# Kernel optimization log

Measured on AMD Instinct MI355X. Metric: run time of the kernel, lower is better.

The kernel has to match this reference:

```python
import math
import jax
import jax.numpy as jnp
from jax import lax

D_MODEL = 2048
BATCH = 4
SEQ = 8192
DEPTH = 2

GRID_W = 64
CTX_LEN = 256
HEAD_DIM = 128
ROPE_THETA = 10000.0

WA_HEADS = 8
WA_KV_HEADS = 2
WINDOW = 128
WA_BLOCK = 128

DF_HEADS = 8
DF_QK_DIM = 64
DF_V_DIM = 2 * DF_QK_DIM
DF_Q_BLOCK = 128

DN_HEADS = 8
DN_DK = 128
DN_DV = 128
DN_CONV = 3
DN_CHUNK = 64

D_FF = 5632
FFN_CONV = 3

LN_EPS = 1e-6
RMS_EPS = 1e-6
DEEPNORM_ALPHA = (2 * DEPTH) ** 0.25
DEEPNORM_BETA = (8 * DEPTH) ** -0.25

WA_Q = WA_HEADS * HEAD_DIM
WA_KV = WA_KV_HEADS * HEAD_DIM
DF_QK = DF_HEADS * 2 * DF_QK_DIM
DF_V = DF_HEADS * DF_V_DIM
DN_QK = DN_HEADS * DN_DK
DN_V = DN_HEADS * DN_DV
DN_QKV = 2 * DN_QK + DN_V
IN_SPLITS = (WA_Q, WA_KV, WA_KV, DF_QK, DF_QK, DF_V, DN_QKV, DN_V, 2 * DN_HEADS, 2 * DN_HEADS, 3 * D_MODEL)
IN_WIDTH = sum(IN_SPLITS)

f32 = jnp.float32


def layer_norm(x, g=None, b=None):
    xf = x.astype(f32)
    mu = jnp.mean(xf, axis=-1, keepdims=True)
    var = jnp.mean(jnp.square(xf - mu), axis=-1, keepdims=True)
    y = (xf - mu) * lax.rsqrt(var + LN_EPS)
    if g is not None:
        y = y * g.astype(f32) + b.astype(f32)
    return y.astype(x.dtype)


def rms_norm(x, w):
    xf = x.astype(f32)
    return xf * lax.rsqrt(jnp.mean(jnp.square(xf), axis=-1, keepdims=True) + RMS_EPS) * w.astype(f32)


def l2_normalize(x):
    return x * lax.rsqrt(jnp.sum(jnp.square(x), axis=-1, keepdims=True) + 1e-6)


def ada_ln(x, shift, scale):
    return layer_norm(x) * (1 + scale[:, None]) + shift[:, None]


def dwconv_centred(x, w, b=None):
    k = w.shape[0]
    pad = k // 2
    n = x.shape[1]
    xp = jnp.pad(x, ((0, 0), (pad, pad), (0, 0)))
    y = xp[:, 0:n] * w[0]
    for i in range(1, k):
        y = y + xp[:, i:i + n] * w[i]
    return y if b is None else y + b


def axial_rope_tables(n, dim):
    rows = n // GRID_W
    row = jnp.repeat(jnp.arange(rows, dtype=f32), GRID_W)
    col = jnp.tile(jnp.arange(GRID_W, dtype=f32), rows)
    axis_dim = dim // 2
    inv_freq = ROPE_THETA ** (-jnp.arange(0, axis_dim, 2, dtype=f32) / axis_dim)
    ang_r = row[:, None] * inv_freq[None]
    ang_c = col[:, None] * inv_freq[None]
    ang = jnp.concatenate([ang_r, ang_r, ang_c, ang_c], axis=-1)
    return jnp.cos(ang), jnp.sin(ang)


def apply_axial_rope(x, cos, sin):
    x1, x2, x3, x4 = jnp.split(x.astype(f32), 4, axis=-1)
    rot = jnp.concatenate([-x2, x1, -x4, x3], axis=-1)
    return (x.astype(f32) * cos[:, None, :] + rot * sin[:, None, :]).astype(x.dtype)


def _in_split(p):
    offs, acc = [], 0
    for w in IN_SPLITS[:-1]:
        acc += w
        offs.append(acc)
    return jnp.split(p, offs, axis=-1)


def window_sink_attention(q, k, v, ck, cv, sink):
    bsz, n, h, d = q.shape
    g = h // WA_KV_HEADS
    nb = n // WA_BLOCK
    scale = d ** -0.5
    qb = q.reshape(bsz, nb, WA_BLOCK, WA_KV_HEADS, g, d)

    def band(t):
        tp = jnp.pad(t, ((0, 0), (WA_BLOCK, WA_BLOCK), (0, 0), (0, 0)))
        tp = tp.reshape(bsz, nb + 2, WA_BLOCK, WA_KV_HEADS, d)
        return jnp.concatenate([tp[:, :-2], tp[:, 1:-1], tp[:, 2:]], axis=2)

    kb, vb = band(k), band(v)
    s_loc = jnp.einsum('bnqkgd,bnjkd->bnkgqj', qb, kb).astype(f32) * scale
    qpos = jnp.arange(nb)[:, None] * WA_BLOCK + jnp.arange(WA_BLOCK)[None]
    kpos = jnp.arange(nb)[:, None] * WA_BLOCK - WA_BLOCK + jnp.arange(3 * WA_BLOCK)[None]
    kp = kpos[:, None, :]
    valid = (kp >= 0) & (kp < n) & (jnp.abs(kp - qpos[:, :, None]) <= WINDOW)
    s_loc = jnp.where(valid[None, :, None, None], s_loc, -jnp.inf)
    s_ctx = jnp.einsum('bnqkgd,bjkd->bnkgqj', qb, ck).astype(f32) * scale
    sink_b = sink.astype(f32).reshape(WA_KV_HEADS, g)[None, None, :, :, None, None]
    m = jnp.maximum(jnp.maximum(s_loc.max(-1, keepdims=True), s_ctx.max(-1, keepdims=True)), sink_b)
    p_loc = jnp.exp(s_loc - m)
    p_ctx = jnp.exp(s_ctx - m)
    inv_den = 1.0 / (p_loc.sum(-1, keepdims=True) + p_ctx.sum(-1, keepdims=True) + jnp.exp(sink_b - m))
    o = (jnp.einsum('bnkgqj,bnjkd->bnqkgd', p_loc * inv_den, vb.astype(f32))
         + jnp.einsum('bnkgqj,bjkd->bnqkgd', p_ctx * inv_den, cv.astype(f32)))
    return o.reshape(bsz, n, h * d)


def ctx_sink_attention(q, k, v, sink):
    bsz, L, h, d = q.shape
    g = h // WA_KV_HEADS
    qg = q.reshape(bsz, L, WA_KV_HEADS, g, d)
    s = jnp.einsum('bqkgd,bjkd->bkgqj', qg, k).astype(f32) * d ** -0.5
    sink_b = sink.astype(f32).reshape(WA_KV_HEADS, g)[None, :, :, None, None]
    m = jnp.maximum(s.max(-1, keepdims=True), sink_b)
    p = jnp.exp(s - m)
    p = p / (p.sum(-1, keepdims=True) + jnp.exp(sink_b - m))
    return jnp.einsum('bkgqj,bjkd->bqkgd', p, v.astype(f32)).reshape(bsz, L, h * d)


def diff_attend(q1, q2, k1, k2, v, lam):
    scale = q1.shape[-1] ** -0.5
    s1 = jnp.einsum('bqhd,bkhd->bhqk', q1, k1).astype(f32) * scale
    s2 = jnp.einsum('bqhd,bkhd->bhqk', q2, k2).astype(f32) * scale
    w = jax.nn.softmax(s1, axis=-1) - lam * jax.nn.softmax(s2, axis=-1)
    return jnp.einsum('bhqk,bkhd->bqhd', w, v.astype(f32))


def diff_attention_blocks(q1, q2, k1, k2, v, lam):
    bsz, n, h, dq = q1.shape
    nb = n // DF_Q_BLOCK

    def blocks(t):
        return jnp.moveaxis(t.reshape(bsz, nb, DF_Q_BLOCK, h, dq), 1, 0)

    o = lax.map(lambda qq: diff_attend(qq[0], qq[1], k1, k2, v, lam), (blocks(q1), blocks(q2)))
    return jnp.moveaxis(o, 0, 1).reshape(bsz, n, h, v.shape[-1])


def diff_post(o, subln, lam_init):
    bsz, n = o.shape[:2]
    return (rms_norm(o, subln) * (1.0 - lam_init)).reshape(bsz, n, DF_V)


def gdn_prep(qkv, conv_w):
    qkv = jax.nn.silu(dwconv_centred(qkv, conv_w)).astype(f32)
    q, k, v = jnp.split(qkv, [DN_QK, 2 * DN_QK], axis=-1)
    bsz, n = q.shape[:2]
    q = l2_normalize(q.reshape(bsz, n, DN_HEADS, DN_DK)) * DN_DK ** -0.5
    k = l2_normalize(k.reshape(bsz, n, DN_HEADS, DN_DK))
    v = v.reshape(bsz, n, DN_HEADS, DN_DV)
    return q, k, v


def gdn_gates(a, b, a_log, dt_bias):
    bsz, n = a.shape[:2]
    a = a.astype(f32).reshape(bsz, n, 2, DN_HEADS)
    b = b.astype(f32).reshape(bsz, n, 2, DN_HEADS)
    g = -jnp.exp(a_log.astype(f32)) * jax.nn.softplus(a + dt_bias.astype(f32))
    return g, jax.nn.sigmoid(b)


def gated_delta_chunked(q, k, v, g, beta, s0, want_out):
    bsz, n, h, dk = k.shape
    dv = v.shape[-1]
    c = DN_CHUNK
    nc = n // c

    def chunks(t):
        return jnp.moveaxis(t.reshape((bsz, nc, c) + t.shape[2:]), 2, 3)

    qc, kc, vc, gc, bc = chunks(q), chunks(k), chunks(v), chunks(g), chunks(beta)
    gcum = jnp.cumsum(gc, axis=-1)
    tril = jnp.tril(jnp.ones((c, c), bool))
    tril_strict = jnp.tril(jnp.ones((c, c), bool), -1)
    decay = jnp.where(tril, jnp.exp(jnp.minimum(gcum[..., :, None] - gcum[..., None, :], 0.0)), 0.0)
    kb = kc * bc[..., None]
    m_low = jnp.where(tril_strict, jnp.einsum('bnhid,bnhjd->bnhij', kb, kc) * decay, 0.0)
    a_mat = m_low + jnp.eye(c, dtype=f32)
    rhs = jnp.concatenate([vc * bc[..., None], kb * jnp.exp(gcum)[..., None]], axis=-1)
    sol = lax.linalg.triangular_solve(a_mat, rhs, left_side=True, lower=True, unit_diagonal=True)
    u, w = sol[..., :dv], sol[..., dv:]
    kdec = kc * jnp.exp(gcum[..., -1:] - gcum)[..., None]
    glast = jnp.exp(gcum[..., -1])
    xs = (u, w, kdec, glast)
    if want_out:
        attn = jnp.einsum('bnhid,bnhjd->bnhij', qc, kc) * decay
        qg = qc * jnp.exp(gcum)[..., None]
        xs = xs + (attn, qg)
    xs = tuple(jnp.moveaxis(t, 1, 0) for t in xs)

    def step(s, inp):
        u_i, w_i, kdec_i, gl_i = inp[:4]
        v_new = u_i - jnp.einsum('bhcd,bhde->bhce', w_i, s)
        s_new = s * gl_i[..., None, None] + jnp.einsum('bhcd,bhce->bhde', kdec_i, v_new)
        o_i = None
        if want_out:
            attn_i, qg_i = inp[4:]
            o_i = jnp.einsum('bhcd,bhde->bhce', qg_i, s) + jnp.einsum('bhij,bhje->bhie', attn_i, v_new)
        return s_new, o_i

    s_final, o = lax.scan(step, s0, xs)
    if not want_out:
        return None, s_final
    o = jnp.moveaxis(jnp.moveaxis(o, 0, 1), 2, 3).reshape(bsz, n, h, dv)
    return o, s_final


def gdn_bidirectional(q, k, v, g, beta, s0, want_out):
    o_f, s_f = gated_delta_chunked(q, k, v, g[:, :, 0], beta[:, :, 0], s0[0], want_out)
    flip = lambda t: jnp.flip(t, axis=1)
    o_b, s_b = gated_delta_chunked(flip(q), flip(k), flip(v), flip(g[:, :, 1]), flip(beta[:, :, 1]), s0[1], want_out)
    o = o_f + flip(o_b) if want_out else None
    return o, (s_f, s_b)


def gdn_output(o, z, w):
    bsz, n = z.shape[:2]
    zf = z.astype(f32).reshape(bsz, n, DN_HEADS, DN_DV)
    return (rms_norm(o, w) * jax.nn.silu(zf)).reshape(bsz, n, DN_V)


def merge_branches(ya, yb, yc, gates, w_pa, w_pb, w_pc, w_o):
    dt = w_o.dtype
    ga, gb, gc = jnp.split(jax.nn.sigmoid(gates.astype(f32)), 3, axis=-1)
    m = ga * (ya.astype(dt) @ w_pa) + gb * (yb.astype(dt) @ w_pb) + gc * (yc.astype(dt) @ w_pc)
    return m.astype(dt) @ w_o

# ... rest of the reference not shown
```

## Files before the change

kernel.hip:

```cpp
#include <hip/hip_runtime.h>
#include <cstdio>
#include <cstdint>
#include <cmath>
namespace pg8 {
#define PG8_LAS __attribute__((address_space(3)))
typedef unsigned short bf16_t;
typedef short bf16x8 __attribute__((ext_vector_type(8)));
typedef float f32x4 __attribute__((ext_vector_type(4)));
typedef unsigned u32x4 __attribute__((ext_vector_type(4)));
constexpr int BM = 256, BK = 64, HALF = 128, HTB = HALF * BK * 2  , STAGE_BYTES = 8 * HTB, NXCD = 8, WGM = 8;

__host__ __device__ __forceinline__ int lds_byte(int r, int c) { const int st = (r >> 4) * 2 + (c >> 5), rr = r & 15, cc = c & 31, ob = rr * 64 + cc * 2; return st * 1024 + (ob ^ (((ob >> 9) & 1) << 5)); }
__host__ __device__ __forceinline__ void stage_rc(int b, int& R, int& C) { const int st = b / 1024, sb = b % 1024, swz = sb ^ (((sb >> 9) & 1) << 5); R = (st >> 1) * 16 + swz / 64; C = (st & 1) * 32 + (swz % 64) / 2; }
__host__ __device__ __forceinline__ int perm32(int rho) { const int n = rho >> 4, i = rho & 15; return 8 * (i >> 2) + 4 * n + (i & 3); }

struct Unit { int pm, pn; };
struct Gemm { const bf16_t* A; const bf16_t* Bt; int M, N, K, lda; };

struct StaticOrder {
    int nM, nN, nwg, G, c;
    __host__ __device__ void init(int M, int N, int G_, int c_) { nM = M / BM; nN = N / BM; nwg = nM * nN; G = G_; c = c_; }
    __host__ __device__ bool next(int i, Unit& u) const {
        const long L = (long)i * G + c; if (L >= nwg) return false;
        int wgid = (int)L; { const int q = nwg / NXCD, r = nwg % NXCD, xcd = wgid % NXCD, off = wgid / NXCD; wgid = (xcd < r ? xcd * (q + 1) : r * (q + 1) + (xcd - r) * q) + off; }
        const int nig = WGM * nN, gid = wgid / nig, fm = gid * WGM, gsz = (nM - fm) < WGM ? (nM - fm) : WGM;
        u.pm = fm + ((wgid % nig) % gsz); u.pn = (wgid % nig) / gsz; return true;
    }
    __device__ __forceinline__ void a_ready(const Unit&) const {}
    __device__ __forceinline__ void done(const Unit&) const {}
};
struct InProjLastOrder : StaticOrder {
    __host__ __device__ void init(int N, int G_, int c_) { StaticOrder::init(64 * BM, N, G_, c_); }
    __host__ __device__ bool next(int i, Unit& u) const {
        const long L = (long)i * G + c;
        if (L < nwg) { StaticOrder::next(i, u); u.pm += 1 + (u.pm >= 32 ? 1 : 0); return true; }
        const int e = (int)(L - nwg); if (e >= 46) return false;
        const int k = e % 23; u.pm = (e >= 23) ? 33 : 0; u.pn = (k < 2) ? 4 + k : (k < 22) ? 8 + k : 58; return true;
    }
};
struct LatentOrder : StaticOrder {
    __host__ __device__ void init(int N, int G_, int c_) { StaticOrder::init(64 * BM, N, G_, c_); }
    __host__ __device__ bool next(int i, Unit& u) const { if (!StaticOrder::next(i, u)) return false; u.pm += 1 + (u.pm >= 32 ? 1 : 0); return true; }
};


__device__ __forceinline__ unsigned cvt_pk_bf16(float lo, float hi) { unsigned r; asm volatile("v_cvt_pk_bf16_f32 %0, %1, %2" : "=v"(r) : "v"(lo), "v"(hi)); return r; }
__device__ __forceinline__ float bf_lo(unsigned w) { return __uint_as_float(w << 16); }
__device__ __forceinline__ float bf_hi(unsigned w) { return __uint_as_float(w & 0xffff0000u); }
__device__ __forceinline__ float sigm(float x) { return 1.0f / (1.0f + __expf(-x)); }

struct EpiF32 {
    static constexpr bool PERM = false, AFTER_DRAIN = false;
    float* C; int ldc;
    __device__ __forceinline__ void operator()(const f32x4 (&acc)[2][2][4][2], const Unit& u, int wr, int wc, int fr, int fq) const {
        const int row0 = u.pm * BM + wr * 64 + fr, col0 = u.pn * BM + wc * 32 + 4 * fq;
#pragma unroll
        for (int ai = 0; ai < 2; ++ai)
#pragma unroll
            for (int m = 0; m < 4; ++m) { float* rowp = C + (size_t)(row0 + ai * HALF + m * 16) * ldc + col0;
#pragma unroll
                for (int bj = 0; bj < 2; ++bj)
#pragma unroll
                    for (int n = 0; n < 2; ++n) *(f32x4*)(rowp + bj * HALF + n * 16) = acc[ai][bj][m][n]; }
    }
};
struct EpiBf16 {
    static constexpr bool PERM = true, AFTER_DRAIN = false;
    bf16_t* O; int ldc;
    __device__ __forceinline__ void operator()(const f32x4 (&acc)[2][2][4][2], const Unit& u, int wr, int wc, int fr, int fq) const {
        const int row0 = u.pm * BM + wr * 64 + fr, col0 = u.pn * BM + wc * 32 + 8 * fq;
#pragma unroll
        for (int ai = 0; ai < 2; ++ai)
#pragma unroll
            for (int m = 0; m < 4; ++m) { bf16_t* rowp = O + (size_t)(row0 + ai * HALF + m * 16) * ldc + col0;
#pragma unroll
                for (int bj = 0; bj < 2; ++bj) { const f32x4 v0 = acc[ai][bj][m][0], v1 = acc[ai][bj][m][1];
                    u32x4 w; w.x = cvt_pk_bf16(v0[0], v0[1]); w.y = cvt_pk_bf16(v0[2], v0[3]); w.z = cvt_pk_bf16(v1[0], v1[1]); w.w = cvt_pk_bf16(v1[2], v1[3]);
                    *(u32x4*)(rowp + bj * HALF) = w; } }
    }
};
template <int MODE> struct EpiMerge {
    static constexpr bool PERM = true, AFTER_DRAIN = false;
// ... 204 lines not shown
constexpr size_t WS_CX = 2 * MiB;
constexpr size_t WS_WIN = 10 * MiB, WS_WPA = 69 * MiB, WS_WPB = 73 * MiB, WS_WPC = 77 * MiB, WS_WO = 81 * MiB, WS_WUP = 89 * MiB, WS_WDN = 133 * MiB;
constexpr size_t WS_H = 155 * MiB;
constexpr size_t WS_AB = 221 * MiB;
constexpr size_t WS_GL = WS_AB + 5 * MiB / 2;
constexpr size_t WS_P = 224 * MiB;
constexpr size_t WS_G = 703 * MiB;
constexpr size_t GU_BYTES = 73728, GU_W = 0, GU_QG = 16384, GU_KD = 32768, GU_AT = 49152, GU_U = 57344;
constexpr size_t WS_END = WS_G + 297 * MiB;
constexpr size_t WS_TOT = WS_G, WS_M = WS_G + 132 * MiB, WS_OX = WS_P, WS_U = WS_P, WS_ACT = WS_G, WS_FX = WS_P;
static_assert((size_t)HR * LDP * 2 <= 479 * MiB && (size_t)4224 * GU_BYTES <= 297 * MiB && (size_t)HR * NUP * 2 <= 479 * MiB && (size_t)HR * DFF * 2 <= 297 * MiB, "d_ws map");
constexpr size_t WS_TRASH = 512 * 1024;
constexpr int CW_BAR = 4096, CW_Q = 16384;
constexpr int RING_BYTES = 131072, LDS_BYTES = 147456, LDSCTL_OFF = LDS_BYTES - 1024;

#define GAS __attribute__((address_space(1)))
#define LAS __attribute__((address_space(3)))
typedef unsigned short bf16_t;
typedef short bf16x8 __attribute__((ext_vector_type(8)));
typedef short s16x4 __attribute__((ext_vector_type(4)));
typedef float f32x4 __attribute__((ext_vector_type(4)));
typedef float f32x2 __attribute__((ext_vector_type(2)));
typedef float f32x16 __attribute__((ext_vector_type(16)));
typedef unsigned u32x4 __attribute__((ext_vector_type(4)));
typedef unsigned u32x2 __attribute__((ext_vector_type(2)));
using pg8::cvt_pk_bf16; using pg8::bf_lo; using pg8::bf_hi; using pg8::sigm;
__device__ __forceinline__ float wave_sum(float v) {
#pragma unroll
    for (int o = 1; o < 64; o <<= 1) v += __shfl_xor(v, o);
    return v;
}
__device__ __forceinline__ int tid_opaque() { int t = threadIdx.x; asm volatile("" : "+v"(t)); return t; }
__device__ __forceinline__ int opaque_s(int v) { asm volatile("" : "+s"(v)); return v; }
__device__ __forceinline__ float silu_f(float x) { return x / (1.0f + __expf(-x)); }
__device__ __forceinline__ int crow(int r, int hi) { return (r & 3) + 8 * (r >> 2) + 4 * hi; }
__device__ __forceinline__ bf16x8 pack8(float a0, float a1, float a2, float a3, float a4, float a5, float a6, float a7) {
    u32x4 w; w.x = cvt_pk_bf16(a0, a1); w.y = cvt_pk_bf16(a2, a3); w.z = cvt_pk_bf16(a4, a5); w.w = cvt_pk_bf16(a6, a7); return __builtin_bit_cast(bf16x8, w); }
typedef short v4i16_t __attribute__((ext_vector_type(4)));
__device__ __forceinline__ s16x4 lds_tr(LAS const unsigned char* p) { return __builtin_bit_cast(s16x4, __builtin_amdgcn_ds_read_tr16_b64_v4i16((LAS v4i16_t*)p)); }
#define MFMA32(a, b, c) __builtin_amdgcn_mfma_f32_32x32x16_bf16((a), (b), (c), 0, 0, 0)

#define XB_TMO      128
#define XB_XCNT(j)  (256  + 64 * (j))
#define XB_XSUB(j)  (1280 + 64 * (j))
#define XB_XGEN(j)  (2304 + 64 * (j))
#define XB_TOP      3328
#define XB_TOPGEN   3392
#define XCD_BAR_WORDS 3456
#define XB_SPIN_CAP (1u << 18)

__device__ __forceinline__ unsigned xb_ld(unsigned* p)              { return __hip_atomic_load(p, __ATOMIC_RELAXED, __HIP_MEMORY_SCOPE_AGENT); }
__device__ __forceinline__ unsigned xb_add(unsigned* p, unsigned v) { return __hip_atomic_fetch_add(p, v, __ATOMIC_RELAXED, __HIP_MEMORY_SCOPE_AGENT); }
__device__ __forceinline__ unsigned xb_xcc_id() { return (unsigned)__builtin_amdgcn_s_getreg((3 << 11) | 20) & 0xFu; }
#define XB_SPIN(cond, bar) do { unsigned _sp = 0; while (cond) { __builtin_amdgcn_s_sleep(1); \
    if ((++_sp & 255u) == 0u) { if (xb_ld(&(bar)[XB_TMO])) break; if (_sp > XB_SPIN_CAP) { atomicAdd(&(bar)[XB_TMO], 1u); break; } } } } while (0)

struct XcdBarrier {
    unsigned* bar; unsigned x;
    volatile LAS unsigned* st;
};

__device__ __forceinline__ XcdBarrier xcd_barrier_post(unsigned* bar, volatile LAS unsigned* st) {
    XcdBarrier b; b.bar = bar; b.x = xb_xcc_id(); b.st = st;
    if (threadIdx.x == 0) (void)xb_add(&bar[XB_XCNT(b.x)], 1u);
    return b;
}
__device__ __forceinline__ void xcd_barrier_complete(unsigned* bar, unsigned x, unsigned& nloc, unsigned& nx) {
// ... 154 lines not shown
        const float* src; float* dst; const float* mod; bool is_ctx; row_src(A, l, half, r, src, dst, mod, is_ctx);
        if (is_ctx && l == 1) continue;
        if (!WITH_H) src = dst;
        if (dry) dst = (float*)(A.ws + WS_TRASH) + (tid >> 6) * DM;
        const float* gate = mod + gate_idx * DM; const bf16_t* yrow = Y + (size_t)r * DM;
        f32x4 v[8];
#pragma unroll
        for (int j = 0; j < 8; ++j) { const int e = 64 * j + lane; const u32x2 yw = *((const u32x2*)yrow + e); const f32x4 yv = (f32x4){bf_lo(yw.x), bf_hi(yw.x), bf_lo(yw.y), bf_hi(yw.y)};
            v[j] = *((const f32x4*)src + e) * DN_ALPHA + *((const f32x4*)gate + e) * yv; }
        float mean, rstd; ln_stats(v, mean, rstd);
#pragma unroll
        for (int j = 0; j < 8; ++j) { const int e = 64 * j + lane; v[j] = (v[j] - mean) * rstd * *((const f32x4*)lng + e) + *((const f32x4*)lnb + e); *((f32x4*)dst + e) = v[j]; }
        if (WITH_H) { ln_stats(v, mean, rstd); ada_store(v, mean, rstd, mod + 3 * DM, mod + 4 * DM, dry ? (bf16_t*)(A.ws + WS_TRASH) + 131072 + (tid >> 6) * DM : H + (size_t)r * DM, lane); }
    }
}
__device__ __forceinline__ void ph_convact(const Args& A, int l_) {
    const int l = opaque_s(l_);
    const int gt = blockIdx.x * NTHR + tid_opaque(), NT = gridDim.x * NTHR;
    const bf16_t* U = (const bf16_t*)(A.ws + WS_U); bf16_t* ACT = (bf16_t*)(A.ws + WS_ACT);
    const float* cw = A.in[I_FCW] + (size_t)l * 3 * NUP; const float* cb = A.in[I_FCB] + (size_t)l * NUP;
    constexpr int NVC = DFF / 8, NRB = HR / 32;
    for (int idx = gt; idx < NRB * NVC; idx += NT) {
        const int rbk = idx / NVC, vc = idx - rbk * NVC, r0 = rbk * 32, tp0 = r0 % RB;
        const bool first_start = (tp0 == 0 || tp0 == CTXL), last_end = (tp0 + 31 == CTXL - 1 || tp0 + 31 == RB - 1);
        const int ca = vc * 8, cbk = DFF + vc * 8;
        float wa[3][8], wb[3][8], ba[8], bb[8];
#pragma unroll
        for (int t = 0; t < 3; ++t) {
#pragma unroll
            for (int k = 0; k < 8; ++k) { wa[t][k] = cw[t * NUP + ca + k]; wb[t][k] = cw[t * NUP + cbk + k]; } }
#pragma unroll
        for (int k = 0; k < 8; ++k) { ba[k] = cb[ca + k]; bb[k] = cb[cbk + k]; }
        const u32x4 z4 = (u32x4){0u, 0u, 0u, 0u};
        u32x4 pa = z4, pb = z4, qa, qb, na, nb;
        if (!first_start) { pa = *(const u32x4*)(U + (size_t)(r0 - 1) * NUP + ca); pb = *(const u32x4*)(U + (size_t)(r0 - 1) * NUP + cbk); }
        qa = *(const u32x4*)(U + (size_t)r0 * NUP + ca); qb = *(const u32x4*)(U + (size_t)r0 * NUP + cbk);
        for (int r = 0; r < 32; ++r) {
            if (r == 31 && last_end) { na = z4; nb = z4; } else { na = *(const u32x4*)(U + (size_t)(r0 + r + 1) * NUP + ca); nb = *(const u32x4*)(U + (size_t)(r0 + r + 1) * NUP + cbk); }
            float o[8];
#pragma unroll
            for (int k = 0; k < 4; ++k) {
                const unsigned a0 = pa[k], a1 = qa[k], a2 = na[k], b0 = pb[k], b1 = qb[k], b2 = nb[k];
                const float xa0 = wa[0][2 * k] * bf_lo(a0) + wa[1][2 * k] * bf_lo(a1) + wa[2][2 * k] * bf_lo(a2) + ba[2 * k];
                const float xa1 = wa[0][2 * k + 1] * bf_hi(a0) + wa[1][2 * k + 1] * bf_hi(a1) + wa[2][2 * k + 1] * bf_hi(a2) + ba[2 * k + 1];
                const float xb0 = wb[0][2 * k] * bf_lo(b0) + wb[1][2 * k] * bf_lo(b1) + wb[2][2 * k] * bf_lo(b2) + bb[2 * k];
                const float xb1 = wb[0][2 * k + 1] * bf_hi(b0) + wb[1][2 * k + 1] * bf_hi(b1) + wb[2][2 * k + 1] * bf_hi(b2) + bb[2 * k + 1];
                o[2 * k] = silu_f(xa0) * xb0; o[2 * k + 1] = silu_f(xa1) * xb1; }
            u32x4 w; w.x = cvt_pk_bf16(o[0], o[1]); w.y = cvt_pk_bf16(o[2], o[3]); w.z = cvt_pk_bf16(o[4], o[5]); w.w = cvt_pk_bf16(o[6], o[7]);
            *(u32x4*)(ACT + (size_t)(r0 + r) * DFF + vc * 8) = w;
            pa = qa; pb = qb; qa = na; qb = nb;
        }
    }
}
__device__ __forceinline__ float max3f(float a, float b, float c) { float r; asm("v_max3_f32 %0, %1, %2, %3" : "=v"(r) : "v"(a), "v"(b), "v"(c)); return r; }
__device__ __forceinline__ float xhalf_max(float m) { auto rr = __builtin_amdgcn_permlane32_swap(__float_as_uint(m), __float_as_uint(m), false, false); float r; asm("v_max_f32_e32 %0, %1, %2" : "=v"(r) : "v"(__uint_as_float(rr[0])), "v"(__uint_as_float(rr[1]))); return r; }
__device__ __forceinline__ float xhalf_sum(float m) { auto rr = __builtin_amdgcn_permlane32_swap(__float_as_uint(m), __float_as_uint(m), false, false); return __uint_as_float(rr[0]) + __uint_as_float(rr[1]); }
#ifndef ATT_EXP
#define ATT_EXP 0
#endif
template <int DQK>
__device__ __forceinline__ void attn_core(LAS unsigned char* lds, const bf16_t* Qrow, int kc0, const bf16_t* K0, const bf16_t* V0, int n0, const bf16_t* K1, const bf16_t* V1, int n1,
                                          bool mask1, int qpos, int k1pos0, f32x16 (&oT)[4], float& mref, float& lsum, bool dryx = false) {
    const int tid = tid_opaque(), lane = tid & 63, r32 = lane & 31, hi = lane >> 5, wave = __builtin_amdgcn_readfirstlane(tid >> 6);
    bf16x8 qf[DQK / 16];
#pragma unroll
    for (int d0 = 0; d0 < DQK / 16; ++d0) qf[d0] = *(const bf16x8*)(Qrow + d0 * 16 + hi * 8);
    const int c0 = 2 * wave, c1 = 2 * wave + 1;
    const unsigned kg0 = (unsigned)((lane ^ c0) * LDP + c0 * 8), kg1 = (unsigned)((lane ^ c1) * LDP + c1 * 8);
    const unsigned vg0 = (unsigned)((16 * (c0 & 3) + (lane >> 2)) * LDP + (4 * (c0 >> 2) + (lane & 3)) * 8), vg1 = (unsigned)((16 * (c1 & 3) + (lane >> 2)) * LDP + (4 * (c1 >> 2) + (lane & 3)) * 8);
    const int vd0 = 49152 + ((c0 >> 2) * 8 + 2 * (c0 & 3)) * 512, vd1 = 49152 + ((c1 >> 2) * 8 + 2 * (c1 & 3)) * 512;
#define AT_DMA_K(t, s) do { const bf16_t* kp_ = ((t) < n0) ? K0 + (size_t)(t) * 64 * LDP : K1 + (size_t)((t) - n0) * 64 * LDP; \
        __builtin_amdgcn_global_load_lds((const unsigned*)(kp_ + kg0), (LAS unsigned*)(lds + (s) * 16384 + c0 * 1024), 16, 0, 0); \
        __builtin_amdgcn_global_load_lds((const unsigned*)(kp_ + kg1), (LAS unsigned*)(lds + (s) * 16384 + c1 * 1024), 16, 0, 0); } while (0)
#define AT_DMA_V(t, s) do { const bf16_t* vp_ = ((t) < n0) ? V0 + (size_t)(t) * 64 * LDP : V1 + (size_t)((t) - n0) * 64 * LDP; \
        __builtin_amdgcn_global_load_lds((const unsigned*)(vp_ + vg0), (LAS unsigned*)(lds + (s) * 16384 + vd0), 16, 0, 0); \
        __builtin_amdgcn_global_load_lds((const unsigned*)(vp_ + vg1), (LAS unsigned*)(lds + (s) * 16384 + vd1), 16, 0, 0); } while (0)
    const int nt = n0 + n1;
    const int vbase = 49152 + (4 * hi + ((lane & 15) >> 2)) * 64 + ((lane >> 4) & 1) * 32 + (lane & 3) * 8;
#define AT_KLD(kb) do { kbo = (kb); if (DQK == 64) { _Pragma("unroll") for (int d0 = 0; d0 < 2; ++d0) { const int c_ = (kc0 >> 3) + 2 * d0 + hi; const int off_ = kbo + c_ * 1024 + ((r32 ^ c_) << 4); \
            kf[2 * d0] = *(LAS const bf16x8*)(lds + off_); kf[2 * d0 + 1] = *(LAS const bf16x8*)(lds + off_ + 512); } } } while (0)
#define AT_QK(P0, P1) do { _Pragma("unroll") for (int r_ = 0; r_ < 16; ++r_) { P0[r_] = 0.f; P1[r_] = 0.f; } \
        if (DQK == 64) { bf16x8 kg[4]; _Pragma("unroll") for (int d0 = 2; d0 < 4; ++d0) { const int c_ = (kc0 >> 3) + 2 * d0 + hi; const int off_ = kbo + c_ * 1024 + ((r32 ^ c_) << 4); \
                kg[2 * d0 - 4] = *(LAS const bf16x8*)(lds + off_); kg[2 * d0 - 3] = *(LAS const bf16x8*)(lds + off_ + 512); } \
// ... 139 lines not shown
        const float rn = post / sqrtf(ss * (1.0f / 128.0f) + 1e-6f);
        const float* sw = A.in[I_SUBLN] + l * 128;
#pragma unroll
        for (int q = 0; q < 4; ++q)
#pragma unroll
            for (int r = 0; r < 16; ++r) oT[q][r] *= rn * sw[32 * q + 8 * (r >> 2) + 4 * hi + (r & 3)];
        attn_store(dry ? (bf16_t*)(A.ws + WS_TRASH) + tid * 128 : P + qrow * LDP + C_QD + h * 128, oT, hi);
    }
    __syncthreads();
}
__device__ __forceinline__ void ph_attention(const Args& A, LAS unsigned char* lds, int l, int half, int it, bool dry) {
    const int tid = tid_opaque();
    unsigned* ctr = (unsigned*)(A.ws + WS_CTL) + CW_Q + 64 * 8 * (2 * it + (dry ? 1 : 0));
    volatile LAS int* qw = (volatile LAS int*)(lds + LDSCTL_OFF + 64);
    const int nq = 128 + 64 + (l == 0 ? 6 : 0);
    const int x0 = (int)(xb_xcc_id() & 7u);
    for (int k = 0; k < 8; ++k) {
        const int x = (x0 + k) & 7;
        for (;;) {
            if (tid == 0) *qw = (int)__hip_atomic_fetch_add(ctr + 64 * x, 1u, __ATOMIC_RELAXED, __HIP_MEMORY_SCOPE_AGENT);
            __syncthreads();
            int j = *qw;
            __syncthreads();
            if (j >= nq) break;
            if (j < 128) { const int s = x + 8 * (j >> 6); attnB_unit(A, lds, l, s >> 3, s & 7, j & 63, false, dry); continue; } j -= 128;
            if (j < 64) { const int u = x * 64 + j; attnA_unit(A, lds, l, u >> 8, (u >> 2) & 63, u & 3, false, dry); continue; } j -= 64;
            if (j < 4) { const int u = x * 4 + j; attnB_unit(A, lds, l, u >> 4, (u >> 1) & 7, u & 1, true, dry); continue; } j -= 4;
            { const int u = x * 2 + j; attnA_unit(A, lds, l, u >> 3, (u >> 2) & 1, u & 3, true, dry); }
        }
    }
}
constexpr int GL_QN = 0, GL_KN = 17408, GL_VK = 34816, GL_MM = 100352, GL_TB = 135168, GPITCH = 272;
#define FNMA(acc, a, b) asm("v_fma_f32 %0, -%1, %2, %0" : "+v"(acc) : "v"(a), "v"(b))
#define BFV(x) __uint_as_float(((unsigned)(unsigned short)(x)) << 16)
__device__ __forceinline__ void gdn_intra_unit(const Args& A, LAS unsigned char* lds, int l_, int bl, int ch, int h) {
    const int l = opaque_s(l_);
    const int tid = tid_opaque(), lane = tid & 63, r32 = lane & 31, hi = lane >> 5, wave = __builtin_amdgcn_readfirstlane(tid >> 6);
    const bf16_t* P = (const bf16_t*)(A.ws + WS_P); const float* AB = (const float*)(A.ws + WS_AB);
    const int uidx0 = ((bl * NCH + ch) * 8 + h) * 2;
    const size_t R0 = (size_t)bl * RB + ch * 64;
    LAS float* VK = (LAS float*)(lds + GL_VK);
    if (wave < 2) {
        const int d = wave; LAS float* TB = (LAS float*)(lds + GL_TB + d * 1024); LAS float* MMd = (LAS float*)(lds + GL_MM + d * 17408);
        const size_t row = R0 + (d ? 63 - lane : lane);
        float g = AB[row * 32 + d * 8 + h]; const float be = AB[row * 32 + 16 + d * 8 + h];
#pragma unroll
        for (int o = 1; o < 64; o <<= 1) { const float t = __shfl_up(g, o); if (lane >= o) g += t; }
        const float glast = __shfl(g, 63); const float eg = __expf(g);
        TB[lane] = g; TB[64 + lane] = be; TB[128 + lane] = eg; TB[192 + lane] = __expf(glast - g);
        MMd[lane * 68 + 64] = be; MMd[lane * 68 + 65] = be * eg;
        if (lane == 0) ((float*)(A.ws + WS_GL))[uidx0 + d] = __expf(glast);
    }
    {
        const int c = tid >> 3, sub = tid & 7;
        const int tp = ch * 64 + c;
        const bool has_prev = !(tp == 0 || tp == CTXL), has_next = !(tp == CTXL - 1 || tp == RB - 1);
        const bf16_t* xr = P + (R0 + c) * LDP + C_QKV + h * 128 + sub * 16;
        const float* cw = A.in[I_DNCONV] + (size_t)l * 3 * 3072 + h * 128 + sub * 16;
#pragma unroll
        for (int mat = 0; mat < 3; ++mat) {
            const bf16_t* xm = xr + mat * 1024; const float* wm = cw + mat * 1024;
            float y[16];
            const u32x4 z4 = (u32x4){0u, 0u, 0u, 0u};
#pragma unroll
            for (int hf = 0; hf < 2; ++hf) {
                const u32x4 xc = *(const u32x4*)(xm + hf * 8);
// ... 42 lines not shown
            for (int r = 0; r < 16; ++r) { const int i = 32 * rbk + crow(r, hi); const float v = (i > cc) ? BETA[i] * acc[r] * __expf(GC[i] - gcc) : 0.f; MM[i * 68 + cc] = v; }
        } else {
            float v[16];
#pragma unroll
            for (int r = 0; r < 16; ++r) { const int j = 32 * rbk + crow(r, hi); v[r] = (cc >= j) ? acc[r] * __expf(gcc - GC[j]) : 0.f; }
            bf16x8* at = (bf16x8*)(A.ws + WS_G + (size_t)(uidx0 + d) * GU_BYTES + GU_AT);
            at[(cbk * 4 + 2 * rbk + 0) * 64 + lane] = pack8(v[0], v[1], v[2], v[3], v[4], v[5], v[6], v[7]);
            at[(cbk * 4 + 2 * rbk + 1) * 64 + lane] = pack8(v[8], v[9], v[10], v[11], v[12], v[13], v[14], v[15]);
        }
    }
    {
        const int d = wave >> 2, w4 = wave & 3;
        LAS const float* EG = (LAS const float*)(lds + GL_TB + d * 1024 + 512); LAS const float* DKS = EG + 64;
        unsigned char* rec = A.ws + WS_G + (size_t)(uidx0 + d) * GU_BYTES;
        if (w4 < 2) {
#pragma unroll
            for (int ff = 0; ff < 8; ++ff) { const int f = w4 * 8 + ff, ib = f >> 3, rb = (f >> 1) & 3, s = f & 1; const int i = 32 * ib + r32, dk0 = 32 * rb + 16 * s + 4 * hi; const int row = d ? 63 - i : i;
                const u32x2 a = *(LAS const u32x2*)(lds + GL_QN + row * GPITCH + dk0 * 2), b = *(LAS const u32x2*)(lds + GL_QN + row * GPITCH + (dk0 + 8) * 2); const float e = EG[i];
                ((bf16x8*)(rec + GU_QG))[f * 64 + lane] = pack8(bf_lo(a.x) * e, bf_hi(a.x) * e, bf_lo(a.y) * e, bf_hi(a.y) * e, bf_lo(b.x) * e, bf_hi(b.x) * e, bf_lo(b.y) * e, bf_hi(b.y) * e); }
        } else {
#pragma unroll
            for (int ff = 0; ff < 8; ++ff) { const int f = (w4 - 2) * 8 + ff, rb = f >> 2, ib = (f >> 1) & 1, s = f & 1; const int i0 = 32 * ib + 16 * s + 4 * hi; const int ia = i0 + ((lane & 15) >> 2);
                LAS const unsigned char* kp = lds + GL_KN + (d ? 63 - ia : ia) * GPITCH + (32 * rb + 16 * ((lane >> 4) & 1) + 4 * (lane & 3)) * 2;
                const s16x4 lo = lds_tr(kp), hh = lds_tr(d ? kp - 8 * GPITCH : kp + 8 * GPITCH);
                const f32x4 s0 = *(LAS const f32x4*)(DKS + i0), s1 = *(LAS const f32x4*)(DKS + i0 + 8);
                ((bf16x8*)(rec + GU_KD))[f * 64 + lane] = pack8(BFV(lo[0]) * s0[0], BFV(lo[1]) * s0[1], BFV(lo[2]) * s0[2], BFV(lo[3]) * s0[3], BFV(hh[0]) * s1[0], BFV(hh[1]) * s1[1], BFV(hh[2]) * s1[2], BFV(hh[3]) * s1[3]);
            }
        }
    }
    __syncthreads();
    float x[64];
    const int dD = opaque_s(wave >> 2), col = tid & 255;
    {
        LAS const float* MMv = (LAS const float*)(lds + GL_MM + dD * 17408); asm volatile("" : "+v"(MMv));
        LAS const float* RHv = VK + col + (dD ? 63 * 256 : 0); asm volatile("" : "+v"(RHv));
        const int colhalf = (col >> 7), strd = dD ? -256 : 256;
#pragma unroll
        for (int i = 0; i < 64; ++i) {
            const f32x2 sc2 = *(LAS const f32x2*)(MMv + i * 68 + 64);
            float a = RHv[i * strd] * (colhalf ? sc2.y : sc2.x), a1 = 0.f, a2 = 0.f, a3 = 0.f;
#pragma unroll
            for (int m4 = 0; m4 < i; m4 += 4) { const f32x4 mm = *(LAS const f32x4*)(MMv + i * 68 + m4);
                FNMA(a, mm[0], x[m4]); if (m4 + 1 < i) FNMA(a1, mm[1], x[m4 + 1]); if (m4 + 2 < i) FNMA(a2, mm[2], x[m4 + 2]); if (m4 + 3 < i) FNMA(a3, mm[3], x[m4 + 3]); }
            x[i] = (a + a1) + (a2 + a3); asm volatile("" ::: "memory");
        }
    }
    __syncthreads();
    {
        unsigned char* rec = A.ws + WS_G + (size_t)(uidx0 + dD) * GU_BYTES;
        if (col < 128) {
            unsigned* up = (unsigned*)(rec + GU_U); const int sl = col >> 5, dvl = col & 31;
#pragma unroll
            for (int ib = 0; ib < 2; ++ib)
#pragma unroll
                for (int p = 0; p < 8; ++p)
#pragma unroll
                    for (int hh = 0; hh < 2; ++hh) { const int i = 32 * ib + (2 * p & 3) + 8 * (2 * p >> 2) + 4 * hh; up[((ib * 4 + sl) * 8 + p) * 64 + hh * 32 + dvl] = cvt_pk_bf16(x[i], x[i + 1]); }
        } else {
            LAS bf16_t* wl = (LAS bf16_t*)(lds + (dD ? GL_KN : GL_QN));
#pragma unroll
            for (int i = 0; i < 64; ++i) wl[i * (GPITCH / 2) + (col - 128)] = (bf16_t)(cvt_pk_bf16(x[i], 0.f) & 0xffffu);
        }
    }
    __syncthreads();
    {
        unsigned char* rec = A.ws + WS_G + (size_t)(uidx0 + dD) * GU_BYTES; const int wl0 = dD ? GL_KN : GL_QN;
#pragma unroll
        for (int ff = 0; ff < 4; ++ff) { const int f = (wave & 3) * 4 + ff, ib = f >> 3, rb = (f >> 1) & 3, s = f & 1; const int i = 32 * ib + r32, dk0 = 32 * rb + 16 * s + 4 * hi;
            const u32x2 a = *(LAS const u32x2*)(lds + wl0 + i * GPITCH + dk0 * 2), b = *(LAS const u32x2*)(lds + wl0 + i * GPITCH + (dk0 + 8) * 2);
            ((u32x4*)(rec + GU_W))[f * 64 + lane] = (u32x4){a.x, a.y, b.x, b.y}; }
    }
    __syncthreads();
}
#undef FNMA
#undef BFV
__device__ __forceinline__ void ph_gdn_intra(const Args& A, LAS unsigned char* lds, int l) {
    for (int u = blockIdx.x; u < HB * NCH * 8; u += gridDim.x) { const int h = u & 7, t = u >> 3, ch = t % NCH, bl = t / NCH; gdn_intra_unit(A, lds, l, bl, ch, h); }
}
constexpr int SC_SLOT = 57344, SC_OST = 2 * SC_SLOT;
__device__ __forceinline__ void gdn_scan_unit(const Args& A, LAS unsigned char* lds, int bl, int h, int d) {
    const int tid = tid_opaque(), lane = tid & 63, r32 = lane & 31, hi = lane >> 5, wave = __builtin_amdgcn_readfirstlane(tid >> 6);
#define SC_CH(step) (d ? ((step) < 4 ? 3 - (step) : NCH + 3 - (step)) : (step))
#define SC_UIDX(step) (((bl * NCH + SC_CH(step)) * 8 + h) * 2 + d)
    if (wave >= 4) {
        const int lw = wave - 4;
#define SC_ISSUE(step, slot) do { const unsigned char* rec_ = A.ws + WS_G + (size_t)SC_UIDX(step) * GU_BYTES + lane * 16; \
        _Pragma("unroll") for (int k_ = 0; k_ < 14; ++k_) __builtin_amdgcn_global_load_lds((const unsigned*)(rec_ + (lw * 14 + k_) * 1024), (LAS unsigned*)(lds + (slot) * SC_SLOT + (lw * 14 + k_) * 1024), 16, 0, 0); } while (0)
        SC_ISSUE(0, 0);
        asm volatile("s_waitcnt vmcnt(0)" ::: "memory"); __builtin_amdgcn_s_barrier();
        for (int step = 0; step < NCH; ++step) {
            if (step + 1 < NCH) SC_ISSUE(step + 1, (step + 1) & 1);
            asm volatile("s_waitcnt vmcnt(0)" ::: "memory"); __builtin_amdgcn_s_barrier();
        }
#undef SC_ISSUE
        return;
    }
    const int sl = wave;
    bf16_t* O = (bf16_t*)(A.ws + WS_H) + (size_t)d * HR * 1024;
    const float* GLv = (const float*)(A.ws + WS_GL);
    LAS unsigned char* ost = lds + SC_OST + sl * 4096;
    f32x16 S[4];
#pragma unroll
    for (int rb = 0; rb < 4; ++rb)
#pragma unroll
        for (int r = 0; r < 16; ++r) S[rb][r] = 0.f;
    unsigned un[16]; float gln;
    { const unsigned* Up = (const unsigned*)(A.ws + WS_G + (size_t)SC_UIDX(0) * GU_BYTES + GU_U) + lane;
// ... 33 lines not shown
#pragma unroll
        for (int ib = 0; ib < 2; ++ib) { vb[ib][0] = pack8(vn[ib][0], vn[ib][1], vn[ib][2], vn[ib][3], vn[ib][4], vn[ib][5], vn[ib][6], vn[ib][7]);
            vb[ib][1] = pack8(vn[ib][8], vn[ib][9], vn[ib][10], vn[ib][11], vn[ib][12], vn[ib][13], vn[ib][14], vn[ib][15]); }
#pragma unroll
        for (int ib = 0; ib < 2; ++ib)
#pragma unroll
            for (int jb = 0; jb < 2; ++jb)
#pragma unroll
                for (int s = 0; s < 2; ++s) o[ib] = MFMA32(*(LAS const bf16x8*)(slot + GU_AT + (ib * 4 + 2 * jb + s) * 1024), vb[jb][s], o[ib]);
#pragma unroll
        for (int rb = 0; rb < 4; ++rb) { S[rb] = S[rb] * gl;
#pragma unroll
            for (int ib = 0; ib < 2; ++ib)
#pragma unroll
                for (int s = 0; s < 2; ++s) S[rb] = MFMA32(*(LAS const bf16x8*)(slot + GU_KD + ((rb * 2 + ib) * 2 + s) * 1024), vb[ib][s], S[rb]); }
#pragma unroll
        for (int ib = 0; ib < 2; ++ib)
#pragma unroll
            for (int r = 0; r < 16; ++r) { const int i = 32 * ib + crow(r, hi); const int c = d ? 63 - i : i; *(LAS bf16_t*)(ost + c * 64 + r32 * 2) = (bf16_t)(cvt_pk_bf16(o[ib][r], 0.f) & 0xffffu); }
        asm volatile("s_waitcnt lgkmcnt(0)" ::: "memory");
        bf16_t* obase = O + ((size_t)bl * RB + ch * 64) * 1024 + h * 128 + 32 * sl;
#pragma unroll
        for (int k = 0; k < 4; ++k) { const int id = k * 64 + lane; const u32x4 v = *(LAS const u32x4*)(ost + id * 16); *(u32x4*)(obase + (size_t)(id >> 2) * 1024 + (id & 3) * 8) = v; }
        asm volatile("s_waitcnt lgkmcnt(0)" ::: "memory"); __builtin_amdgcn_s_barrier();
    }
#undef SC_CH
#undef SC_UIDX
}
__device__ __forceinline__ void ph_gdn_post(const Args& A, int l_, bool dry) {
    const int l = opaque_s(l_);
    const int tid = tid_opaque(), lane = tid & 63, gw = blockIdx.x * NWAVES + (tid >> 6), NGW = gridDim.x * NWAVES;
    const bf16_t* OF = (const bf16_t*)(A.ws + WS_H); const bf16_t* OB = OF + (size_t)HR * 1024; bf16_t* P = (bf16_t*)(A.ws + WS_P);
    const float* nw = A.in[I_DNNORM] + l * 128 + (lane & 7) * 16;
    for (int r = gw; r < HR; r += NGW) {
        const u32x4 f0 = *(const u32x4*)(OF + (size_t)r * 1024 + lane * 16), f1 = *(const u32x4*)(OF + (size_t)r * 1024 + lane * 16 + 8);
        const u32x4 b0 = *(const u32x4*)(OB + (size_t)r * 1024 + lane * 16), b1 = *(const u32x4*)(OB + (size_t)r * 1024 + lane * 16 + 8);
        bf16_t* zp = P + (size_t)r * LDP + C_Z + lane * 16;
        const u32x4 z0 = *(const u32x4*)zp, z1 = *(const u32x4*)(zp + 8);
        float o[16], z[16]; float ss = 0.f;
#pragma unroll
        for (int k = 0; k < 4; ++k) { o[2 * k] = bf_lo(f0[k]) + bf_lo(b0[k]); o[2 * k + 1] = bf_hi(f0[k]) + bf_hi(b0[k]); o[8 + 2 * k] = bf_lo(f1[k]) + bf_lo(b1[k]); o[8 + 2 * k + 1] = bf_hi(f1[k]) + bf_hi(b1[k]);
            z[2 * k] = bf_lo(z0[k]); z[2 * k + 1] = bf_hi(z0[k]); z[8 + 2 * k] = bf_lo(z1[k]); z[8 + 2 * k + 1] = bf_hi(z1[k]); }
#pragma unroll
        for (int e = 0; e < 16; ++e) ss += o[e] * o[e];
        ss += __shfl_xor(ss, 1); ss += __shfl_xor(ss, 2); ss += __shfl_xor(ss, 4);
        const float rn = 1.0f / sqrtf(ss * (1.0f / 128.0f) + 1e-6f);
#pragma unroll
        for (int e = 0; e < 16; ++e) o[e] = o[e] * rn * nw[e] * silu_f(z[e]);
        u32x4 w0, w1; w0.x = cvt_pk_bf16(o[0], o[1]); w0.y = cvt_pk_bf16(o[2], o[3]); w0.z = cvt_pk_bf16(o[4], o[5]); w0.w = cvt_pk_bf16(o[6], o[7]);
        w1.x = cvt_pk_bf16(o[8], o[9]); w1.y = cvt_pk_bf16(o[10], o[11]); w1.z = cvt_pk_bf16(o[12], o[13]); w1.w = cvt_pk_bf16(o[14], o[15]);
        bf16_t* zo = dry ? (bf16_t*)(A.ws + WS_TRASH) + tid * 16 : zp;
        *(u32x4*)zo = w0; *(u32x4*)(zo + 8) = w1;
    }
}
constexpr int NPH = 1 + 14 * 4;
__host__ __device__ inline bool phase_is_noop(int id) { if (id == 0) return false; const int it = (id - 1) / 14, k = (id - 1) % 14; return (k == 0 && it != 2) || k == 6; }
__global__ void __launch_bounds__(NTHR, 2) fwd(Args A0) {
    extern __shared__ __attribute__((aligned(16))) unsigned char lds_raw[];
    LAS unsigned char* lds = (LAS unsigned char*)lds_raw;
    volatile LAS unsigned* MISC = (volatile LAS unsigned*)(lds + LDSCTL_OFF + 320);
    for (int u = threadIdx.x; u < (LDS_BYTES - LDSCTL_OFF) / 4; u += NTHR) ((LAS unsigned*)(lds + LDSCTL_OFF))[u] = 0u;
    __syncthreads();
    const int lo = A0.ph_lo, hi = A0.ph_hi, G = gridDim.x, bid = blockIdx.x;
    unsigned char* ws0 = A0.ws;
    XcdBarrier bar; bar.bar = (unsigned*)(ws0 + WS_CTL) + CW_BAR; bar.x = 0; bar.st = nullptr;
    if (hi - lo > 1) bar = xcd_barrier_post((unsigned*)(ws0 + WS_CTL) + CW_BAR, MISC + 8);
#ifndef PHMASK
#define PHMASK 0x7fff
#endif
#ifndef DUP_MASK
#define DUP_MASK 0
#endif
#define EXTRA_BAR 0
#define GA_ true
#define GS_ true
#define RUNK(k, id, ...) do { if (((PHMASK >> (k)) & 1) && lo <= (id) && (id) < hi) { \
    KA_T ap_ = (KA_T)__builtin_amdgcn_kernarg_segment_ptr(); asm volatile("" : "+s"(ap_)); const Args& A = *(const Args*)ap_; unsigned char* ws = A.ws; \
    bf16_t* H = (bf16_t*)(ws + WS_H); bf16_t* P = (bf16_t*)(ws + WS_P); (void)H; (void)P; \
    if ((DUP_MASK >> (k)) & 1) { dry = true; __VA_ARGS__; xcd_barrier(bar); dry = false; } \
    __VA_ARGS__; if ((id) + 1 < hi) { xcd_barrier(bar); if (EXTRA_BAR) { xcd_barrier(bar); xcd_barrier(bar); } } } } while (0)
    typedef const __attribute__((address_space(4))) Args* KA_T;
    bool dry = false;
    RUNK(14, 0, { ph_prologue(A, lds); __syncthreads(); ph_weights(A, lds, 0); });
    for (int it = 0; it < 4; ++it) {
        const int l = it >> 1, half = it & 1, base = 1 + 14 * it;
// ... 65 lines not shown
```

Measured before the change: 17.26 ms.

## Tune GEMM group size, faster sigmoid, batch loads in convact and gdn_post

Changes the GEMM tile-group width WGM from 8 to 4. Rewrites sigmoid and SiLU to use hardware exp2 and reciprocal intrinsics. Batches four rows of loads in the ConvFFN activation loop and two rows in the GDN post-norm loop to raise memory-level parallelism. Changes the GDN triangular solve to broadcast matrix coefficients with readlane into scalar-operand FMAs instead of LDS vector loads. Each part trades a little precision, register pressure or L2 locality for lower latency.

```diff
diff --git a/kernel.hip b/kernel.hip
--- a/kernel.hip
+++ b/kernel.hip
@@ -8,7 +8,7 @@
 typedef short bf16x8 __attribute__((ext_vector_type(8)));
 typedef float f32x4 __attribute__((ext_vector_type(4)));
 typedef unsigned u32x4 __attribute__((ext_vector_type(4)));
-constexpr int BM = 256, BK = 64, HALF = 128, HTB = HALF * BK * 2  , STAGE_BYTES = 8 * HTB, NXCD = 8, WGM = 8;
+constexpr int BM = 256, BK = 64, HALF = 128, HTB = HALF * BK * 2  , STAGE_BYTES = 8 * HTB, NXCD = 8, WGM = 4;
 
 __host__ __device__ __forceinline__ int lds_byte(int r, int c) { const int st = (r >> 4) * 2 + (c >> 5), rr = r & 15, cc = c & 31, ob = rr * 64 + cc * 2; return st * 1024 + (ob ^ (((ob >> 9) & 1) << 5)); }
 __host__ __device__ __forceinline__ void stage_rc(int b, int& R, int& C) { const int st = b / 1024, sb = b % 1024, swz = sb ^ (((sb >> 9) & 1) << 5); R = (st >> 1) * 16 + swz / 64; C = (st & 1) * 32 + (swz % 64) / 2; }
@@ -47,7 +47,7 @@
 __device__ __forceinline__ unsigned cvt_pk_bf16(float lo, float hi) { unsigned r; asm volatile("v_cvt_pk_bf16_f32 %0, %1, %2" : "=v"(r) : "v"(lo), "v"(hi)); return r; }
 __device__ __forceinline__ float bf_lo(unsigned w) { return __uint_as_float(w << 16); }
 __device__ __forceinline__ float bf_hi(unsigned w) { return __uint_as_float(w & 0xffff0000u); }
-__device__ __forceinline__ float sigm(float x) { return 1.0f / (1.0f + __expf(-x)); }
+__device__ __forceinline__ float sigm(float x) { return __builtin_amdgcn_rcpf(1.0f + __builtin_amdgcn_exp2f(x * -1.4426950408889634f)); }
 
 struct EpiF32 {
     static constexpr bool PERM = false, AFTER_DRAIN = false;
@@ -318,7 +318,7 @@
 }
 __device__ __forceinline__ int tid_opaque() { int t = threadIdx.x; asm volatile("" : "+v"(t)); return t; }
 __device__ __forceinline__ int opaque_s(int v) { asm volatile("" : "+s"(v)); return v; }
-__device__ __forceinline__ float silu_f(float x) { return x / (1.0f + __expf(-x)); }
+__device__ __forceinline__ float silu_f(float x) { return x * sigm(x); }
 __device__ __forceinline__ int crow(int r, int hi) { return (r & 3) + 8 * (r >> 2) + 4 * hi; }
 __device__ __forceinline__ bf16x8 pack8(float a0, float a1, float a2, float a3, float a4, float a5, float a6, float a7) {
     u32x4 w; w.x = cvt_pk_bf16(a0, a1); w.y = cvt_pk_bf16(a2, a3); w.z = cvt_pk_bf16(a4, a5); w.w = cvt_pk_bf16(a6, a7); return __builtin_bit_cast(bf16x8, w); }
@@ -539,23 +539,29 @@
 #pragma unroll
         for (int k = 0; k < 8; ++k) { ba[k] = cb[ca + k]; bb[k] = cb[cbk + k]; }
         const u32x4 z4 = (u32x4){0u, 0u, 0u, 0u};
-        u32x4 pa = z4, pb = z4, qa, qb, na, nb;
+        u32x4 pa = z4, pb = z4, qa, qb;
         if (!first_start) { pa = *(const u32x4*)(U + (size_t)(r0 - 1) * NUP + ca); pb = *(const u32x4*)(U + (size_t)(r0 - 1) * NUP + cbk); }
         qa = *(const u32x4*)(U + (size_t)r0 * NUP + ca); qb = *(const u32x4*)(U + (size_t)r0 * NUP + cbk);
-        for (int r = 0; r < 32; ++r) {
-            if (r == 31 && last_end) { na = z4; nb = z4; } else { na = *(const u32x4*)(U + (size_t)(r0 + r + 1) * NUP + ca); nb = *(const u32x4*)(U + (size_t)(r0 + r + 1) * NUP + cbk); }
-            float o[8];
-#pragma unroll
-            for (int k = 0; k < 4; ++k) {
-                const unsigned a0 = pa[k], a1 = qa[k], a2 = na[k], b0 = pb[k], b1 = qb[k], b2 = nb[k];
-                const float xa0 = wa[0][2 * k] * bf_lo(a0) + wa[1][2 * k] * bf_lo(a1) + wa[2][2 * k] * bf_lo(a2) + ba[2 * k];
-                const float xa1 = wa[0][2 * k + 1] * bf_hi(a0) + wa[1][2 * k + 1] * bf_hi(a1) + wa[2][2 * k + 1] * bf_hi(a2) + ba[2 * k + 1];
-                const float xb0 = wb[0][2 * k] * bf_lo(b0) + wb[1][2 * k] * bf_lo(b1) + wb[2][2 * k] * bf_lo(b2) + bb[2 * k];
-                const float xb1 = wb[0][2 * k + 1] * bf_hi(b0) + wb[1][2 * k + 1] * bf_hi(b1) + wb[2][2 * k + 1] * bf_hi(b2) + bb[2 * k + 1];
-                o[2 * k] = silu_f(xa0) * xb0; o[2 * k + 1] = silu_f(xa1) * xb1; }
-            u32x4 w; w.x = cvt_pk_bf16(o[0], o[1]); w.y = cvt_pk_bf16(o[2], o[3]); w.z = cvt_pk_bf16(o[4], o[5]); w.w = cvt_pk_bf16(o[6], o[7]);
-            *(u32x4*)(ACT + (size_t)(r0 + r) * DFF + vc * 8) = w;
-            pa = qa; pb = qb; qa = na; qb = nb;
+        for (int rq = 0; rq < 32; rq += 4) {
+            u32x4 na[4], nb[4];
+#pragma unroll
+            for (int k4 = 0; k4 < 4; ++k4) { const int r = rq + k4;
+                if (r == 31 && last_end) { na[k4] = z4; nb[k4] = z4; } else { na[k4] = *(const u32x4*)(U + (size_t)(r0 + r + 1) * NUP + ca); nb[k4] = *(const u32x4*)(U + (size_t)(r0 + r + 1) * NUP + cbk); } }
+#pragma unroll
+            for (int k4 = 0; k4 < 4; ++k4) { const int r = rq + k4;
+                float o[8];
+#pragma unroll
+                for (int k = 0; k < 4; ++k) {
+                    const unsigned a0 = pa[k], a1 = qa[k], a2 = na[k4][k], b0 = pb[k], b1 = qb[k], b2 = nb[k4][k];
+                    const float xa0 = wa[0][2 * k] * bf_lo(a0) + wa[1][2 * k] * bf_lo(a1) + wa[2][2 * k] * bf_lo(a2) + ba[2 * k];
+                    const float xa1 = wa[0][2 * k + 1] * bf_hi(a0) + wa[1][2 * k + 1] * bf_hi(a1) + wa[2][2 * k + 1] * bf_hi(a2) + ba[2 * k + 1];
+                    const float xb0 = wb[0][2 * k] * bf_lo(b0) + wb[1][2 * k] * bf_lo(b1) + wb[2][2 * k] * bf_lo(b2) + bb[2 * k];
+                    const float xb1 = wb[0][2 * k + 1] * bf_hi(b0) + wb[1][2 * k + 1] * bf_hi(b1) + wb[2][2 * k + 1] * bf_hi(b2) + bb[2 * k + 1];
+                    o[2 * k] = silu_f(xa0) * xb0; o[2 * k + 1] = silu_f(xa1) * xb1; }
+                u32x4 w; w.x = cvt_pk_bf16(o[0], o[1]); w.y = cvt_pk_bf16(o[2], o[3]); w.z = cvt_pk_bf16(o[4], o[5]); w.w = cvt_pk_bf16(o[6], o[7]);
+                *(u32x4*)(ACT + (size_t)(r0 + r) * DFF + vc * 8) = w;
+                pa = qa; pb = qb; qa = na[k4]; qb = nb[k4];
+            }
         }
     }
 }
@@ -761,6 +767,7 @@
 }
 constexpr int GL_QN = 0, GL_KN = 17408, GL_VK = 34816, GL_MM = 100352, GL_TB = 135168, GPITCH = 272;
 #define FNMA(acc, a, b) asm("v_fma_f32 %0, -%1, %2, %0" : "+v"(acc) : "v"(a), "v"(b))
+#define FNMS(acc, a, b) asm("v_fma_f32 %0, -%1, %2, %0" : "+v"(acc) : "s"(a), "v"(b))
 #define BFV(x) __uint_as_float(((unsigned)(unsigned short)(x)) << 16)
 __device__ __forceinline__ void gdn_intra_unit(const Args& A, LAS unsigned char* lds, int l_, int bl, int ch, int h) {
     const int l = opaque_s(l_);
@@ -869,16 +876,17 @@
     float x[64];
     const int dD = opaque_s(wave >> 2), col = tid & 255;
     {
-        LAS const float* MMv = (LAS const float*)(lds + GL_MM + dD * 17408); asm volatile("" : "+v"(MMv));
+        LAS const float* MMv = (LAS const float*)(lds + GL_MM + dD * 17408) + lane; asm volatile("" : "+v"(MMv));
         LAS const float* RHv = VK + col + (dD ? 63 * 256 : 0); asm volatile("" : "+v"(RHv));
         const int colhalf = (col >> 7), strd = dD ? -256 : 256;
 #pragma unroll
         for (int i = 0; i < 64; ++i) {
-            const f32x2 sc2 = *(LAS const f32x2*)(MMv + i * 68 + 64);
+            const int rowv = __float_as_int(MMv[i * 68]);
+            const f32x2 sc2 = *(LAS const f32x2*)(MMv - lane + i * 68 + 64);
             float a = RHv[i * strd] * (colhalf ? sc2.y : sc2.x), a1 = 0.f, a2 = 0.f, a3 = 0.f;
 #pragma unroll
-            for (int m4 = 0; m4 < i; m4 += 4) { const f32x4 mm = *(LAS const f32x4*)(MMv + i * 68 + m4);
-                FNMA(a, mm[0], x[m4]); if (m4 + 1 < i) FNMA(a1, mm[1], x[m4 + 1]); if (m4 + 2 < i) FNMA(a2, mm[2], x[m4 + 2]); if (m4 + 3 < i) FNMA(a3, mm[3], x[m4 + 3]); }
+            for (int m = 0; m < i; ++m) { const float s = __int_as_float(__builtin_amdgcn_readlane(rowv, m));
+                if ((m & 3) == 0) FNMS(a, s, x[m]); else if ((m & 3) == 1) FNMS(a1, s, x[m]); else if ((m & 3) == 2) FNMS(a2, s, x[m]); else FNMS(a3, s, x[m]); }
             x[i] = (a + a1) + (a2 + a3); asm volatile("" ::: "memory");
         }
     }
@@ -910,6 +918,7 @@
     __syncthreads();
 }
 #undef FNMA
+#undef FNMS
 #undef BFV
 __device__ __forceinline__ void ph_gdn_intra(const Args& A, LAS unsigned char* lds, int l) {
     for (int u = blockIdx.x; u < HB * NCH * 8; u += gridDim.x) { const int h = u & 7, t = u >> 3, ch = t % NCH, bl = t / NCH; gdn_intra_unit(A, lds, l, bl, ch, h); }
@@ -1009,25 +1018,31 @@
     const int tid = tid_opaque(), lane = tid & 63, gw = blockIdx.x * NWAVES + (tid >> 6), NGW = gridDim.x * NWAVES;
     const bf16_t* OF = (const bf16_t*)(A.ws + WS_H); const bf16_t* OB = OF + (size_t)HR * 1024; bf16_t* P = (bf16_t*)(A.ws + WS_P);
     const float* nw = A.in[I_DNNORM] + l * 128 + (lane & 7) * 16;
-    for (int r = gw; r < HR; r += NGW) {
-        const u32x4 f0 = *(const u32x4*)(OF + (size_t)r * 1024 + lane * 16), f1 = *(const u32x4*)(OF + (size_t)r * 1024 + lane * 16 + 8);
-        const u32x4 b0 = *(const u32x4*)(OB + (size_t)r * 1024 + lane * 16), b1 = *(const u32x4*)(OB + (size_t)r * 1024 + lane * 16 + 8);
-        bf16_t* zp = P + (size_t)r * LDP + C_Z + lane * 16;
-        const u32x4 z0 = *(const u32x4*)zp, z1 = *(const u32x4*)(zp + 8);
-        float o[16], z[16]; float ss = 0.f;
-#pragma unroll
-        for (int k = 0; k < 4; ++k) { o[2 * k] = bf_lo(f0[k]) + bf_lo(b0[k]); o[2 * k + 1] = bf_hi(f0[k]) + bf_hi(b0[k]); o[8 + 2 * k] = bf_lo(f1[k]) + bf_lo(b1[k]); o[8 + 2 * k + 1] = bf_hi(f1[k]) + bf_hi(b1[k]);
-            z[2 * k] = bf_lo(z0[k]); z[2 * k + 1] = bf_hi(z0[k]); z[8 + 2 * k] = bf_lo(z1[k]); z[8 + 2 * k + 1] = bf_hi(z1[k]); }
-#pragma unroll
-        for (int e = 0; e < 16; ++e) ss += o[e] * o[e];
-        ss += __shfl_xor(ss, 1); ss += __shfl_xor(ss, 2); ss += __shfl_xor(ss, 4);
-        const float rn = 1.0f / sqrtf(ss * (1.0f / 128.0f) + 1e-6f);
-#pragma unroll
-        for (int e = 0; e < 16; ++e) o[e] = o[e] * rn * nw[e] * silu_f(z[e]);
-        u32x4 w0, w1; w0.x = cvt_pk_bf16(o[0], o[1]); w0.y = cvt_pk_bf16(o[2], o[3]); w0.z = cvt_pk_bf16(o[4], o[5]); w0.w = cvt_pk_bf16(o[6], o[7]);
-        w1.x = cvt_pk_bf16(o[8], o[9]); w1.y = cvt_pk_bf16(o[10], o[11]); w1.z = cvt_pk_bf16(o[12], o[13]); w1.w = cvt_pk_bf16(o[14], o[15]);
-        bf16_t* zo = dry ? (bf16_t*)(A.ws + WS_TRASH) + tid * 16 : zp;
-        *(u32x4*)zo = w0; *(u32x4*)(zo + 8) = w1;
+    for (int r0 = 2 * gw; r0 < HR; r0 += 2 * NGW) {
+        u32x4 f0[2], f1[2], b0[2], b1[2], z0[2], z1[2];
+#pragma unroll
+        for (int k = 0; k < 2; ++k) { const size_t r = (size_t)(r0 + k);
+            f0[k] = *(const u32x4*)(OF + r * 1024 + lane * 16); f1[k] = *(const u32x4*)(OF + r * 1024 + lane * 16 + 8);
+            b0[k] = *(const u32x4*)(OB + r * 1024 + lane * 16); b1[k] = *(const u32x4*)(OB + r * 1024 + lane * 16 + 8);
+            const bf16_t* zq = P + r * LDP + C_Z + lane * 16; z0[k] = *(const u32x4*)zq; z1[k] = *(const u32x4*)(zq + 8); }
+#pragma unroll
+        for (int k = 0; k < 2; ++k) { const size_t r = (size_t)(r0 + k);
+            bf16_t* zp = P + r * LDP + C_Z + lane * 16;
+            float o[16], z[16]; float ss = 0.f;
+#pragma unroll
+            for (int q = 0; q < 4; ++q) { o[2 * q] = bf_lo(f0[k][q]) + bf_lo(b0[k][q]); o[2 * q + 1] = bf_hi(f0[k][q]) + bf_hi(b0[k][q]); o[8 + 2 * q] = bf_lo(f1[k][q]) + bf_lo(b1[k][q]); o[8 + 2 * q + 1] = bf_hi(f1[k][q]) + bf_hi(b1[k][q]);
+                z[2 * q] = bf_lo(z0[k][q]); z[2 * q + 1] = bf_hi(z0[k][q]); z[8 + 2 * q] = bf_lo(z1[k][q]); z[8 + 2 * q + 1] = bf_hi(z1[k][q]); }
+#pragma unroll
+            for (int e = 0; e < 16; ++e) ss += o[e] * o[e];
+            ss += __shfl_xor(ss, 1); ss += __shfl_xor(ss, 2); ss += __shfl_xor(ss, 4);
+            const float rn = 1.0f / sqrtf(ss * (1.0f / 128.0f) + 1e-6f);
+#pragma unroll
+            for (int e = 0; e < 16; ++e) o[e] = o[e] * rn * nw[e] * silu_f(z[e]);
+            u32x4 w0, w1; w0.x = cvt_pk_bf16(o[0], o[1]); w0.y = cvt_pk_bf16(o[2], o[3]); w0.z = cvt_pk_bf16(o[4], o[5]); w0.w = cvt_pk_bf16(o[6], o[7]);
+            w1.x = cvt_pk_bf16(o[8], o[9]); w1.y = cvt_pk_bf16(o[10], o[11]); w1.z = cvt_pk_bf16(o[12], o[13]); w1.w = cvt_pk_bf16(o[14], o[15]);
+            bf16_t* zo = dry ? (bf16_t*)(A.ws + WS_TRASH) + tid * 16 : zp;
+            *(u32x4*)zo = w0; *(u32x4*)(zo + 8) = w1;
+        }
     }
 }
 constexpr int NPH = 1 + 14 * 4;
```

New measurement: 16.95 ms. No clear change (-1.8%).
